# Kernel tuning notes

Measured on AMD Instinct MI355X. Metric: run time of the kernel, lower is better.

Reference implementation:

```python
import math
import jax, jax.numpy as jnp
from jax import lax

D_MODEL = 1024
BATCH = 4
SEQ = 4096
DEPTH = 4

N_MIXERS = 2
N_MLA = (DEPTH + 1) // 2
N_SSD = DEPTH // 2
N_SUB = 3
EPS = 1e-6

D_FF = 2816

MLA_HEADS = 16
Q_LORA = 384
KV_LORA = 256
QK_NOPE = 64
QK_ROPE = 32
QK_HEAD = QK_NOPE + QK_ROPE
V_HEAD = 64
MLA_A_DIM = Q_LORA + KV_LORA + QK_ROPE
ROPE_THETA = 10000.0
Q_BLOCK = 128
MAX_POS_OFFSET = 1024

SSD_EXPAND = 2
D_INNER = SSD_EXPAND * D_MODEL
SSD_HEAD_DIM = 64
SSD_HEADS = D_INNER // SSD_HEAD_DIM
SSD_GROUPS = 4
SSD_STATE = 128
CONV_WIDTH = 4
CHUNK = 128
CONV_DIM = D_INNER + 2 * SSD_GROUPS * SSD_STATE
IN_PROJ_DIM = 2 * D_INNER + 2 * SSD_GROUPS * SSD_STATE + SSD_HEADS
DT_MIN = 0.001
DT_MAX = 0.1


def rms_norm(x, gain):
    xf = x.astype(jnp.float32)
    y = xf * lax.rsqrt(jnp.mean(xf * xf, axis=-1, keepdims=True) + EPS)
    return (y * gain.astype(jnp.float32)).astype(x.dtype)


def modulate(x, gain, mod):
    return rms_norm(x, gain) * (1 + mod[:, None, 1]) + mod[:, None, 0]


def swiglu(h, w_gu, w_down):
    g, u = jnp.split(h @ w_gu, 2, axis=-1)
    return (jax.nn.silu(g) * u) @ w_down


def rope_tables(positions):
    inv = 1.0 / (ROPE_THETA ** (jnp.arange(0, QK_ROPE, 2, dtype=jnp.float32) / QK_ROPE))
    ang = positions.astype(jnp.float32)[..., None] * inv
    return jnp.cos(ang), jnp.sin(ang)


def apply_rope(x, cos, sin):
    x1, x2 = jnp.split(x, 2, axis=-1)
    cos = cos[:, :, None].astype(x.dtype)
    sin = sin[:, :, None].astype(x.dtype)
    return jnp.concatenate([x1 * cos - x2 * sin, x1 * sin + x2 * cos], axis=-1)


def causal_block_attention(q, k, v):
    Bn, S, H, Dh = q.shape
    Dv = v.shape[-1]
    nb = S // Q_BLOCK
    scale = Dh ** -0.5
    qb = q.reshape(Bn, nb, Q_BLOCK, H, Dh).transpose(1, 0, 3, 2, 4)
    kt = k.transpose(0, 2, 1, 3)
    vt = v.transpose(0, 2, 1, 3)
    k_pos = jnp.arange(S)

    def one_block(args):
        q_blk, i = args
        s = jnp.einsum('bhqd,bhkd->bhqk', q_blk, kt, preferred_element_type=jnp.float32) * scale
        q_pos = i * Q_BLOCK + jnp.arange(Q_BLOCK)
        s = jnp.where(k_pos[None, :] <= q_pos[:, None], s, -jnp.inf)
        p = jax.nn.softmax(s, axis=-1).astype(vt.dtype)
        return jnp.einsum('bhqk,bhkd->bhqd', p, vt)

    o = lax.map(one_block, (qb, jnp.arange(nb)))
    return o.transpose(1, 0, 3, 2, 4).reshape(Bn, S, H, Dv)


def mla_mixer(h, cos, sin, w_a, q_a_gain, kv_a_gain, w_qb, w_kvb, q_gain, k_gain, w_o):
    Bn, S, _ = h.shape
    q_lat, kv_lat, k_rope = jnp.split(h @ w_a, [Q_LORA, Q_LORA + KV_LORA], axis=-1)
    q = (rms_norm(q_lat, q_a_gain) @ w_qb).reshape(Bn, S, MLA_HEADS, QK_HEAD)
    kv = (rms_norm(kv_lat, kv_a_gain) @ w_kvb).reshape(Bn, S, MLA_HEADS, QK_NOPE + V_HEAD)
    k_nope, v = jnp.split(kv, [QK_NOPE], axis=-1)
    k_rope = jnp.broadcast_to(k_rope[:, :, None, :], (Bn, S, MLA_HEADS, QK_ROPE))
    k = jnp.concatenate([k_nope, k_rope], axis=-1)
    q = rms_norm(q, q_gain)
    k = rms_norm(k, k_gain)
    q = jnp.concatenate([q[..., :QK_NOPE], apply_rope(q[..., QK_NOPE:], cos, sin)], axis=-1)
    k = jnp.concatenate([k[..., :QK_NOPE], apply_rope(k[..., QK_NOPE:], cos, sin)], axis=-1)
    o = causal_block_attention(q, k, v)
    return o.reshape(Bn, S, MLA_HEADS * V_HEAD) @ w_o


def causal_depthwise_conv(u, w, b):
    out = lax.conv_general_dilated(
        u, w[:, None, :].astype(u.dtype), window_strides=(1,), padding=[(CONV_WIDTH - 1, 0)],
        dimension_numbers=('NWC', 'WIO', 'NWC'), feature_group_count=u.shape[-1])
    return out + b


def ssd_chunked_scan(x, dt, A, Bm, Cm):
    Bn, S, H, P = x.shape
    G, N = Bm.shape[2], Bm.shape[3]
    K = H // G
    nc = S // CHUNK
    f32 = jnp.float32
    xdt = (x.astype(f32) * dt[..., None]).reshape(Bn, nc, CHUNK, G, K, P)
    a = (dt * A).reshape(Bn, nc, CHUNK, G, K).transpose(0, 1, 3, 4, 2)
    Bc = Bm.astype(f32).reshape(Bn, nc, CHUNK, G, N)
    Cc = Cm.astype(f32).reshape(Bn, nc, CHUNK, G, N)
    a_cum = jnp.cumsum(a, axis=-1)
    seg = a_cum[..., :, None] - a_cum[..., None, :]
    causal = jnp.tril(jnp.ones((CHUNK, CHUNK), dtype=bool))
    decay_ls = jnp.exp(jnp.where(causal, seg, -jnp.inf))
    cb = jnp.einsum('bclgn,bcsgn->bcgls', Cc, Bc)
    y_diag = jnp.einsum('bcgls,bcgkls,bcsgkp->bclgkp', cb, decay_ls, xdt)
    decay_to_end = jnp.exp(a_cum[..., -1:] - a_cum)
    states = jnp.einsum('bclgn,bcgkl,bclgkp->bcgkpn', Bc, decay_to_end, xdt)
    chunk_decay = jnp.exp(a_cum[..., -1])

    def step(carry, inp):
        st, dec = inp
        return carry * dec[..., None, None] + st, carry

    init = jnp.zeros((Bn, G, K, P, N), f32)
    _, prev = lax.scan(step, init, (states.transpose(1, 0, 2, 3, 4, 5), chunk_decay.transpose(1, 0, 2, 3)))
    prev = prev.transpose(1, 0, 2, 3, 4, 5)
    y_off = jnp.einsum('bclgn,bcgkpn,bcgkl->bclgkp', Cc, prev, jnp.exp(a_cum))
    return (y_diag + y_off).reshape(Bn, S, H, P).astype(x.dtype)


def ssd_mixer(h, w_in, conv_w, conv_b, dt_bias, a_log, d_skip, norm_gain, w_out):
    Bn, S, _ = h.shape
    z, xbc, dt = jnp.split(h @ w_in, [D_INNER, D_INNER + CONV_DIM], axis=-1)
    xbc = jax.nn.silu(causal_depthwise_conv(xbc, conv_w, conv_b))
    xs, Bm, Cm = jnp.split(xbc, [D_INNER, D_INNER + SSD_GROUPS * SSD_STATE], axis=-1)
    xs = xs.reshape(Bn, S, SSD_HEADS, SSD_HEAD_DIM)
    Bm = Bm.reshape(Bn, S, SSD_GROUPS, SSD_STATE)
    Cm = Cm.reshape(Bn, S, SSD_GROUPS, SSD_STATE)
    dt = jax.nn.softplus(dt.astype(jnp.float32) + dt_bias.astype(jnp.float32))
    A = -jnp.exp(a_log.astype(jnp.float32))
    y = ssd_chunked_scan(xs, dt, A, Bm, Cm)
    y = (y + d_skip[:, None] * xs).reshape(Bn, S, D_INNER)
    g = (y * jax.nn.silu(z)).reshape(Bn, S, SSD_GROUPS, D_INNER // SSD_GROUPS)
    g = rms_norm(g, norm_gain.reshape(SSD_GROUPS, D_INNER // SSD_GROUPS)).reshape(Bn, S, D_INNER)
    return g @ w_out


def setup_inputs(seed: int = 0) -> dict:
    key = jax.random.key(seed)
    ks = jax.random.split(key, 32)
    f32 = jnp.float32

    def nrm(k, shape, fan_in, mult=1.0):
        return jax.random.normal(k, shape, f32) * (mult * fan_in ** -0.5)

    def gain(k, shape):
        return 1.0 + 0.02 * jax.random.normal(k, shape, f32)

    x = jax.random.normal(ks[0], (BATCH, SEQ, D_MODEL), f32)
    c = jax.random.normal(ks[1], (BATCH, D_MODEL), f32)
    positions = (jax.random.randint(ks[2], (BATCH, 1), 0, MAX_POS_OFFSET, dtype=jnp.int32)
                 + jnp.arange(SEQ, dtype=jnp.int32)[None, :])
    norm_gain = gain(ks[3], (DEPTH, N_SUB, D_MODEL))
    ada_w = nrm(ks[4], (DEPTH, D_MODEL, N_SUB * 3 * D_MODEL), D_MODEL, 0.5)
    ada_b = 0.02 * jax.random.normal(ks[5], (DEPTH, N_SUB * 3 * D_MODEL), f32)
    ffn_w_gu = nrm(ks[6], (DEPTH, 2, D_MODEL, 2 * D_FF), D_MODEL)
    ffn_w_down = nrm(ks[7], (DEPTH, 2, D_FF, D_MODEL), D_FF)
    mla_w_a = nrm(ks[8], (N_MLA, D_MODEL, MLA_A_DIM), D_MODEL)
    mla_q_a_gain = gain(ks[9], (N_MLA, Q_LORA))
    mla_kv_a_gain = gain(ks[10], (N_MLA, KV_LORA))
    mla_w_qb = nrm(ks[11], (N_MLA, Q_LORA, MLA_HEADS * QK_HEAD), Q_LORA)
    mla_w_kvb = nrm(ks[12], (N_MLA, KV_LORA, MLA_HEADS * (QK_NOPE + V_HEAD)), KV_LORA)
    mla_q_gain = gain(ks[13], (N_MLA, QK_HEAD))
    mla_k_gain = gain(ks[14], (N_MLA, QK_HEAD))
    mla_w_o = nrm(ks[15], (N_MLA, MLA_HEADS * V_HEAD, D_MODEL), MLA_HEADS * V_HEAD)
    ssd_w_in = nrm(ks[16], (N_SSD, D_MODEL, IN_PROJ_DIM), D_MODEL)
    ssd_conv_w = nrm(ks[17], (N_SSD, CONV_WIDTH, CONV_DIM), CONV_WIDTH)
    ssd_conv_b = 0.02 * jax.random.normal(ks[18], (N_SSD, CONV_DIM), f32)
    dt0 = jnp.exp(jax.random.uniform(ks[19], (N_SSD, SSD_HEADS), f32, math.log(DT_MIN), math.log(DT_MAX)))
    ssd_dt_bias = dt0 + jnp.log(-jnp.expm1(-dt0))
    ssd_a_log = jnp.log(jax.random.uniform(ks[20], (N_SSD, SSD_HEADS), f32, 1.0, 16.0))
    ssd_d = gain(ks[21], (N_SSD, SSD_HEADS))
    ssd_norm_gain = gain(ks[22], (N_SSD, D_INNER))
    ssd_w_out = nrm(ks[23], (N_SSD, D_INNER, D_MODEL), D_INNER)
    return {
        'x': x, 'c': c, 'positions': positions,
        'norm_gain': norm_gain, 'ada_w': ada_w, 'ada_b': ada_b,
        'ffn_w_gu': ffn_w_gu, 'ffn_w_down': ffn_w_down,
        'mla_w_a': mla_w_a, 'mla_q_a_gain': mla_q_a_gain, 'mla_kv_a_gain': mla_kv_a_gain,
        'mla_w_qb': mla_w_qb, 'mla_w_kvb': mla_w_kvb, 'mla_q_gain': mla_q_gain,
        'mla_k_gain': mla_k_gain, 'mla_w_o': mla_w_o,
        'ssd_w_in': ssd_w_in, 'ssd_conv_w': ssd_conv_w, 'ssd_conv_b': ssd_conv_b,
        'ssd_dt_bias': ssd_dt_bias, 'ssd_a_log': ssd_a_log, 'ssd_d': ssd_d,
        'ssd_norm_gain': ssd_norm_gain, 'ssd_w_out': ssd_w_out,
    }


def reference(x, c, positions, norm_gain, ada_w, ada_b, ffn_w_gu, ffn_w_down,
              mla_w_a, mla_q_a_gain, mla_kv_a_gain, mla_w_qb, mla_w_kvb, mla_q_gain,
              mla_k_gain, mla_w_o, ssd_w_in, ssd_conv_w, ssd_conv_b, ssd_dt_bias,
              ssd_a_log, ssd_d, ssd_norm_gain, ssd_w_out):
    Bn = x.shape[0]
    cos, sin = rope_tables(positions)
    mods = jnp.einsum('bd,lde->lbe', jax.nn.silu(c), ada_w) + ada_b[:, None, :]
    mods = mods.reshape(DEPTH, Bn, N_SUB, 3, D_MODEL)
    for i in range(DEPTH):
        m = mods[i]
        j = i // N_MIXERS
        h = modulate(x, norm_gain[i, 0], m[:, 0])
        x = x + 0.5 * m[:, None, 0, 2] * swiglu(h, ffn_w_gu[i, 0], ffn_w_down[i, 0])
        h = modulate(x, norm_gain[i, 1], m[:, 1])
        if i % N_MIXERS == 0:
            y = mla_mixer(h, cos, sin, mla_w_a[j], mla_q_a_gain[j], mla_kv_a_gain[j], mla_w_qb[j],
                          mla_w_kvb[j], mla_q_gain[j], mla_k_gain[j], mla_w_o[j])
        else:
            y = ssd_mixer(h, ssd_w_in[j], ssd_conv_w[j], ssd_conv_b[j], ssd_dt_bias[j], ssd_a_log[j],
                          ssd_d[j], ssd_norm_gain[j], ssd_w_out[j])
        x = x + m[:, None, 1, 2] * y
        h = modulate(x, norm_gain[i, 2], m[:, 2])
        x = x + 0.5 * m[:, None, 2, 2] * swiglu(h, ffn_w_gu[i, 1], ffn_w_down[i, 1])
    return x
```

## Files before the change

kernel.hip:

```cpp
#include <hip/hip_runtime.h>
#include <hip/hip_cooperative_groups.h>
#include <cstdio>
#include <cstdint>
#include <cmath>
namespace cg = cooperative_groups;

#define LAS __attribute__((address_space(3)))
#define DI __device__ __forceinline__
typedef unsigned short bf16_t;
typedef short bf16x8 __attribute__((ext_vector_type(8)));
typedef short s16x4 __attribute__((ext_vector_type(4)));
typedef float f32x4 __attribute__((ext_vector_type(4)));
typedef float f32x2 __attribute__((ext_vector_type(2)));
typedef float f32x16 __attribute__((ext_vector_type(16)));
typedef unsigned u32x4 __attribute__((ext_vector_type(4)));
typedef unsigned u32x2 __attribute__((ext_vector_type(2)));
typedef __bf16 bf16x2_t __attribute__((ext_vector_type(2)));
typedef LAS unsigned char* ldsp;

constexpr int DM = 1024, NBATCH = 4, SEQ = 4096, T = NBATCH * SEQ, DEPTH = 4;
constexpr int DFF = 2816;
constexpr int HEADS = 16, QL = 384, KVL = 256, QKH = 96, ADIM = 672, ADIMP = 768;
constexpr int DIN = 2048, SSDH = 32, INP = 5152, INPP = 5376, ZXW = 5120, CONVD = 3072;
constexpr float EPS = 1e-6f;
// ... 126 lines not shown
    bf16_t* O; int ldc; int nbf; float* dt;
    DI void operator()(const f32x4 (&acc)[2][2][4][2], const Unit& u, int wr, int wc, int fr, int fq) const {
        const int row0 = u.pm * BM + wr * 64 + fr; const int c0 = u.pn * BM + wc * 32 + 8 * fq;
#pragma unroll
        for (int ai = 0; ai < 2; ++ai)
#pragma unroll
            for (int m = 0; m < 4; ++m) { const int row = row0 + ai * HALF + m * 16;
#pragma unroll
                for (int bj = 0; bj < 2; ++bj) { const int c = c0 + bj * HALF; const f32x4 v0 = acc[ai][bj][m][0], v1 = acc[ai][bj][m][1];
                    if (c < nbf) { u32x4 w; w.x = pk2(v0[0], v0[1]); w.y = pk2(v0[2], v0[3]); w.z = pk2(v1[0], v1[1]); w.w = pk2(v1[2], v1[3]);
                        *(u32x4*)(O + (size_t)row * ldc + c) = w; }
                    else if (dt != nullptr && c < nbf + 32) { float* d = dt + (size_t)row * 32 + (c - nbf); *(f32x4*)d = v0; *(f32x4*)(d + 4) = v1; } } }
    }
};
struct EpiRes {
    static constexpr bool PERM = false;
    const float* xin; float* xout; const float* gate; bf16_t* xb; const float* gain_n; const float* mods_n; float* slots; unsigned* cnt; float gs; int fused; unsigned expect; int pad_;
    DI void operator()(f32x4 (&acc)[2][2][4][2], const Unit& u, int wr, int wc, int fr, int fq) const {
        const int col0 = u.pn * BM + wc * 32 + 4 * fq; const float* g = gate + (size_t)(u.pm >> 4) * 9216;
        {
            f32x4 gv[2][2];
#pragma unroll
            for (int bj = 0; bj < 2; ++bj)
#pragma unroll
                for (int n = 0; n < 2; ++n) gv[bj][n] = *(const f32x4*)(g + col0 + bj * HALF + n * 16) * gs;
#pragma unroll
            for (int ai = 0; ai < 2; ++ai)
#pragma unroll
                for (int m = 0; m < 4; ++m) { const int row = u.pm * BM + ai * HALF + wr * 64 + m * 16 + fr; const size_t off = (size_t)row * DM + col0;
                    float sq = 0.f;
#pragma unroll
                    for (int bj = 0; bj < 2; ++bj)
#pragma unroll
                        for (int n = 0; n < 2; ++n) { const f32x4 xi = *(const f32x4*)(xin + off + bj * HALF + n * 16);
                            const f32x4 o = xi + gv[bj][n] * acc[ai][bj][m][n];
                            if (!fused) *(f32x4*)(xout + off + bj * HALF + n * 16) = o;
                            acc[ai][bj][m][n] = o;
                            sq += (o[0] * o[0] + o[1] * o[1]) + (o[2] * o[2] + o[3] * o[3]); }
                    if (fused) { sq += __shfl_xor(sq, 16); sq += __shfl_xor(sq, 32);
                        if (fq == 0) __hip_atomic_store(slots + (size_t)row * 16 + u.pn * 4 + wc, sq, __ATOMIC_RELAXED, __HIP_MEMORY_SCOPE_AGENT); }
                    if (m & 1) asm volatile("" ::: "memory"); }
        }
        if (!fused) return;
        asm volatile("s_waitcnt vmcnt(0)" ::: "memory");
        unsigned* c = cnt + 64 * u.pm;
        if (fr == 0 && fq == 0) __hip_atomic_fetch_add(c, 1u, __ATOMIC_RELAXED, __HIP_MEMORY_SCOPE_AGENT);
#pragma unroll
        for (int ai = 0; ai < 2; ++ai)
#pragma unroll
            for (int m = 0; m < 4; ++m) { const size_t off = (size_t)(u.pm * BM + ai * HALF + wr * 64 + m * 16 + fr) * DM + col0;
#pragma unroll
                for (int bj = 0; bj < 2; ++bj)
#pragma unroll
                    for (int n = 0; n < 2; ++n) *(f32x4*)(xout + off + bj * HALF + n * 16) = acc[ai][bj][m][n]; }
        if (fr == 0 && fq == 0) {
            unsigned it = 0;
            while (__hip_atomic_load(c, __ATOMIC_RELAXED, __HIP_MEMORY_SCOPE_AGENT) < expect && ++it < (1u << 21)) __builtin_amdgcn_s_sleep(2);
        }
        asm volatile("" ::: "memory");
        const float* sh = mods_n + (size_t)(u.pm >> 4) * 9216;
        f32x4 gsc[2][2], shv[2][2];
#pragma unroll
        for (int bj = 0; bj < 2; ++bj)
#pragma unroll
            for (int n = 0; n < 2; ++n) { const int c4 = col0 + bj * HALF + n * 16;
                gsc[bj][n] = *(const f32x4*)(gain_n + c4) * (*(const f32x4*)(sh + 1024 + c4) + 1.0f); shv[bj][n] = *(const f32x4*)(sh + c4); }
#pragma unroll
        for (int ai = 0; ai < 2; ++ai)
#pragma unroll
            for (int m = 0; m < 4; ++m) { const int row = u.pm * BM + ai * HALF + wr * 64 + m * 16 + fr; const size_t off = (size_t)row * DM + col0;
                const float* sp = slots + (size_t)row * 16 + 4 * fq;
                float t = (__hip_atomic_load(sp, __ATOMIC_RELAXED, __HIP_MEMORY_SCOPE_AGENT) + __hip_atomic_load(sp + 1, __ATOMIC_RELAXED, __HIP_MEMORY_SCOPE_AGENT))
                        + (__hip_atomic_load(sp + 2, __ATOMIC_RELAXED, __HIP_MEMORY_SCOPE_AGENT) + __hip_atomic_load(sp + 3, __ATOMIC_RELAXED, __HIP_MEMORY_SCOPE_AGENT));
                t += __shfl_xor(t, 16); t += __shfl_xor(t, 32);
                const float rs = rsqrtf(t * (1.0f / DM) + EPS);
#pragma unroll
                for (int bj = 0; bj < 2; ++bj)
#pragma unroll
                    for (int n = 0; n < 2; ++n) { const f32x4 hv = acc[ai][bj][m][n] * rs * gsc[bj][n] + shv[bj][n];
                        u32x2 w; w.x = pk2(hv[0], hv[1]); w.y = pk2(hv[2], hv[3]); *(u32x2*)(xb + off + bj * HALF + n * 16) = w; } }
    }
};

template <class Epi, bool ALIGN_EPI = true>
DI void gemm_phase(ldsp lds, const Gemm g, const StaticOrder S, const Epi E) {
    const int tid = opaque_tid(), wid = __builtin_amdgcn_readfirstlane(tid >> 6), lane = tid & 63, wr = wid >> 2, wc = wid & 3, fr = lane & 15, fq = lane >> 4;
    const int K = g.K, nt = K / BK, lda = g.lda;
    unsigned voffA[2], voffB[2];
#pragma unroll
    for (int i = 0; i < 2; ++i) { int R, C; stage_rc(tid * 16 + i * 8192, R, C); const int Rb = Epi::PERM ? ((R & ~31) + perm32(R & 31)) : R;
        voffA[i] = (unsigned)(R * lda + C) * 2u; voffB[i] = (unsigned)(Rb * K + C) * 2u; }
    const size_t kstep = (size_t)(BK * 2);
    const size_t hstepA = (size_t)HALF * lda * 2, hstepB = (size_t)HALF * K * 2;
    const size_t tstepA = 2 * hstepA, tstepB = 2 * hstepB;
    const unsigned ldsw = (unsigned)wid * 1024u;
    const int aoff = lds_byte(wr * 64 + fr, fq * 8), boff = lds_byte(wc * 32 + fr, fq * 8);
#define PG8_SA(b, h) (((b) * 2 + (h)) * HTB)
#define PG8_SB(b, h) ((4 + (b) * 2 + (h)) * HTB)
#define PG8_STAGE(bufoff, gbase, voff) do { _Pragma("unroll") for (int _i = 0; _i < 2; ++_i) \
        __builtin_amdgcn_global_load_lds((const unsigned*)((const char*)(gbase) + (voff)[_i]), (LAS unsigned*)(lds + (bufoff) + ldsw + _i * 8192), 16, 0, 0); } while (0)
#define PG8_LDA(dst, b, h) do { _Pragma("unroll") for (int m = 0; m < 4; ++m) _Pragma("unroll") for (int k = 0; k < 2; ++k) dst[m][k] = *(const LAS bf16x8*)(lds + PG8_SA(b, h) + aoff + m * 2048 + k * 1024); } while (0)
#define PG8_LDB(dst, b, h) do { _Pragma("unroll") for (int n = 0; n < 2; ++n) _Pragma("unroll") for (int k = 0; k < 2; ++k) dst[n][k] = *(const LAS bf16x8*)(lds + PG8_SB(b, h) + boff + n * 2048 + k * 1024); } while (0)
#define PG8_MMA(ai, bj, At, Bt) do { __builtin_amdgcn_s_setprio(1); _Pragma("unroll") for (int m = 0; m < 4; ++m) _Pragma("unroll") for (int n = 0; n < 2; ++n) _Pragma("unroll") for (int k = 0; k < 2; ++k) \
        acc[ai][bj][m][n] = __builtin_amdgcn_mfma_f32_16x16x32_bf16(Bt[n][k], At[m][k], acc[ai][bj][m][n], 0, 0, 0); __builtin_amdgcn_s_setprio(0); } while (0)
#define PG8_WAIT_V(n) asm volatile("s_waitcnt vmcnt(" #n ")" ::: "memory")
#define PG8_WAIT_L(n) asm volatile("s_waitcnt lgkmcnt(" #n ")" ::: "memory")
#define PG8_BAR __builtin_amdgcn_s_barrier()
#define PG8_SCHED __builtin_amdgcn_sched_barrier(0)
    Unit cur, nxt; int ui = 0;
    if (!S.next(0, cur)) return;
    f32x4 acc[2][2][4][2];
#pragma unroll
    for (int a = 0; a < 2; ++a)
#pragma unroll
        for (int b = 0; b < 2; ++b)
#pragma unroll
            for (int m = 0; m < 4; ++m)
#pragma unroll
                for (int n = 0; n < 2; ++n) acc[a][b][m][n] = (f32x4){0.f, 0.f, 0.f, 0.f};
    bf16x8 At[4][2], B0[2][2], B1[2][2];
    const char* cA = (const char*)g.A + (size_t)cur.pm * tstepA; const char* cB = (const char*)g.Bt + (size_t)cur.pn * tstepB;
    PG8_STAGE(PG8_SB(0, 0), cB, voffB); PG8_STAGE(PG8_SB(0, 1), cB + hstepB, voffB); PG8_STAGE(PG8_SA(0, 0), cA, voffA); PG8_STAGE(PG8_SA(0, 1), cA + hstepA, voffA);
    if (wr == 1) PG8_BAR;
    PG8_WAIT_V(2); PG8_BAR;
    PG8_STAGE(PG8_SB(1, 0), cB + kstep, voffB); PG8_STAGE(PG8_SA(1, 0), cA + kstep, voffA); PG8_STAGE(PG8_SB(1, 1), cB + hstepB + kstep, voffB);
    PG8_WAIT_V(6); PG8_BAR;
    for (;;) {
        const bool has_next = S.next(ui + 1, nxt);
        const char* nA = has_next ? (const char*)g.A + (size_t)nxt.pm * tstepA : cA; const char* nB = has_next ? (const char*)g.Bt + (size_t)nxt.pn * tstepB : cB;
        for (int t = 0; t < nt; t += 2) {
            const bool last = (t == nt - 2);
            const char* a1 = cA + (size_t)(t + 1) * kstep;
            const char* a2 = last ? nA : cA + (size_t)(t + 2) * kstep; const char* b2 = last ? nB : cB + (size_t)(t + 2) * kstep;
            const char* a3 = a2 + kstep; const char* b3 = b2 + kstep;
            PG8_LDB(B0, 0, 0); PG8_LDB(B1, 0, 1); PG8_SCHED; PG8_LDA(At, 0, 0); PG8_STAGE(PG8_SA(1, 1), a1 + hstepA, voffA);
            PG8_WAIT_V(8); PG8_WAIT_L(0); PG8_BAR; PG8_MMA(0, 0, At, B0); PG8_MMA(0, 1, At, B1); PG8_BAR; PG8_SCHED;
            PG8_LDA(At, 0, 1); PG8_STAGE(PG8_SB(0, 0), b2, voffB); PG8_STAGE(PG8_SB(0, 1), b2 + hstepB, voffB); PG8_STAGE(PG8_SA(0, 0), a2, voffA);
            PG8_WAIT_V(8); PG8_WAIT_L(0); PG8_BAR; PG8_MMA(1, 0, At, B0); PG8_MMA(1, 1, At, B1); PG8_BAR; PG8_SCHED;
            PG8_LDB(B0, 1, 0); PG8_LDB(B1, 1, 1); PG8_SCHED; PG8_LDA(At, 1, 0); PG8_STAGE(PG8_SA(0, 1), a2 + hstepA, voffA);
            PG8_WAIT_V(8); PG8_WAIT_L(0); PG8_BAR; PG8_MMA(0, 0, At, B0); PG8_MMA(0, 1, At, B1); PG8_BAR; PG8_SCHED;
            PG8_LDA(At, 1, 1); PG8_STAGE(PG8_SB(1, 0), b3, voffB); PG8_STAGE(PG8_SB(1, 1), b3 + hstepB, voffB); PG8_STAGE(PG8_SA(1, 0), a3, voffA);
            PG8_WAIT_V(8); PG8_WAIT_L(0); PG8_BAR; PG8_MMA(1, 0, At, B0); PG8_MMA(1, 1, At, B1); PG8_BAR; PG8_SCHED;
        }
        if constexpr (ALIGN_EPI) { if (wr == 0) PG8_BAR; }
        E(acc, cur, wr, wc, fr, fq);
        if (!has_next) break;
#pragma unroll
        for (int a = 0; a < 2; ++a)
#pragma unroll
            for (int b = 0; b < 2; ++b)
#pragma unroll
                for (int m = 0; m < 4; ++m)
#pragma unroll
                    for (int n = 0; n < 2; ++n) acc[a][b][m][n] = (f32x4){0.f, 0.f, 0.f, 0.f};
        cur = nxt; cA = nA; cB = nB; ++ui;
        if constexpr (ALIGN_EPI) { if (wr == 1) PG8_BAR; }
    }
    PG8_WAIT_V(0);
    if constexpr (!ALIGN_EPI) { if (wr == 0) PG8_BAR; }
    PG8_BAR;
#undef PG8_SA
#undef PG8_SB
#undef PG8_STAGE
#undef PG8_LDA
#undef PG8_LDB
#undef PG8_MMA
#undef PG8_WAIT_V
#undef PG8_WAIT_L
#undef PG8_BAR
#undef PG8_SCHED
}
}

DI void cvt_item(const float* W, int K, int N, bf16_t* WT, const float* kgain, int half, LAS float* scr, int item, int lane) {
    const int nblk = N / 32, kb = item / nblk, nb = item % nblk, k0 = 64 * kb, n0 = 32 * nb;
    const int kq = lane >> 3, nq = lane & 7;
    f32x4 v[8];
#pragma unroll
    for (int i = 0; i < 8; ++i) v[i] = *(const f32x4*)(W + (size_t)(k0 + 8 * i + kq) * N + n0 + 4 * nq);
#pragma unroll
    for (int i = 0; i < 8; ++i) { const int kk = 8 * i + kq; const float gk = kgain ? kgain[k0 + kk] : 1.0f;
        LAS float* d = scr + kk * 33 + 4 * nq; d[0] = v[i][0] * gk; d[1] = v[i][1] * gk; d[2] = v[i][2] * gk; d[3] = v[i][3] * gk; }
    asm volatile("s_waitcnt lgkmcnt(0)" ::: "memory");
    const int c = lane & 7;
#pragma unroll
    for (int j = 0; j < 4; ++j) { const int n = (lane >> 3) + 8 * j; const LAS float* s = scr + (8 * c) * 33 + n;
        u32x4 o; o.x = pk2(s[0 * 33], s[1 * 33]); o.y = pk2(s[2 * 33], s[3 * 33]); o.z = pk2(s[4 * 33], s[5 * 33]); o.w = pk2(s[6 * 33], s[7 * 33]);
        const int ns = n0 + n; const int nd = half ? (ns < half ? 2 * ns : 2 * (ns - half) + 1) : ns;
        *(u32x4*)(WT + (size_t)nd * K + k0 + 8 * c) = o; }
    asm volatile("s_waitcnt lgkmcnt(0)" ::: "memory");
}

DI void phase0(PPtr p, ldsp lds, int tid, int wave, int lane) {
    LAS float* sc = (LAS float*)lds;
    LAS float* red = (LAS float*)(lds + 16384);
    LAS float* red2 = (LAS float*)(lds + 16384 + 32768);
    for (int i = tid; i < 4096; i += 512) { const float v = p->c[i]; sc[i] = v / (1.0f + __expf(-v)); }
    __syncthreads();
    float* mods = (float*)(p->ws + WS_MODS);
    const int cgp = tid & 7, ks = tid >> 3;
    for (int item = blockIdx.x; item < 1152; item += gridDim.x) {
        const int ge0 = item * 32, l = ge0 / 9216, e0 = ge0 % 9216;
        const float* W = p->ada_w + (size_t)l * 1024 * 9216 + e0 + 4 * cgp;
        f32x4 acc[4];
#pragma unroll
        for (int b = 0; b < 4; ++b) acc[b] = (f32x4){0.f, 0.f, 0.f, 0.f};
        f32x4 wv[16];
#pragma unroll
        for (int kk = 0; kk < 16; ++kk) wv[kk] = *(const f32x4*)(W + (size_t)(ks * 16 + kk) * 9216);
#pragma unroll
        for (int kk = 0; kk < 16; ++kk) { const int k = ks * 16 + kk;
#pragma unroll
            for (int b = 0; b < 4; ++b) acc[b] += wv[kk] * sc[b * 1024 + k]; }
#pragma unroll
        for (int b = 0; b < 4; ++b) *(LAS f32x4*)(red + ks * 128 + b * 32 + 4 * cgp) = acc[b];
        __syncthreads();
        { const int oc = tid & 127, part = tid >> 7; float s = 0.f;
#pragma unroll
          for (int j = 0; j < 16; ++j) s += red[(part * 16 + j) * 128 + oc];
          red2[part * 128 + oc] = s; }
        __syncthreads();
        if (tid < 128) { const float s = (red2[tid] + red2[128 + tid]) + (red2[256 + tid] + red2[384 + tid]);
            const int b = tid >> 5, col = tid & 31;
            mods[(size_t)(l * 4 + b) * 9216 + e0 + col] = s + p->ada_b[l * 9216 + e0 + col]; }
    }
    LAS float* scr = (LAS float*)(lds + 65536 + wave * 8448);
    const int gw = blockIdx.x * 8 + wave, ngw = gridDim.x * 8;
    constexpr int I_GU = 16 * 176, I_DN = 44 * 32, I_A = 16 * 21, I_QB = 6 * 48, I_KVB = 4 * 64, I_O = 16 * 32, I_IN = 16 * 161, I_OUT = 32 * 32;
    constexpr int NITEMS = 8 * I_GU + 8 * I_DN + 2 * (I_A + I_QB + I_KVB + I_O + I_IN + I_OUT);
    for (int it = gw; it < NITEMS; it += ngw) {
        int r = it; const float* src; bf16_t* dst; const float* kg = nullptr; int K, N, half = 0, li, m;
        if (r < 8 * I_GU) { m = r / I_GU; li = r % I_GU; K = 1024; N = 5632; half = 2816; src = p->ffn_w_gu + (size_t)m * 1024 * 5632; dst = (bf16_t*)(p->ws + WS_WGU + m * SZ_WGU); }
        else if ((r -= 8 * I_GU) < 8 * I_DN) { m = r / I_DN; li = r % I_DN; K = 2816; N = 1024; src = p->ffn_w_down + (size_t)m * 2816 * 1024; dst = (bf16_t*)(p->ws + WS_WDN + m * SZ_WDN); }
        else if ((r -= 8 * I_DN) < 2 * I_A) { m = r / I_A; li = r % I_A; K = 1024; N = ADIM; src = p->mla_w_a + (size_t)m * 1024 * ADIM; dst = (bf16_t*)(p->ws + WS_WA + m * SZ_WA); }
        else if ((r -= 2 * I_A) < 2 * I_QB) { m = r / I_QB; li = r % I_QB; K = 384; N = 1536; src = p->mla_w_qb + (size_t)m * 384 * 1536; dst = (bf16_t*)(p->ws + WS_WQB + m * SZ_WQB); kg = p->mla_q_a_gain + m * 384; }
        else if ((r -= 2 * I_QB) < 2 * I_KVB) { m = r / I_KVB; li = r % I_KVB; K = 256; N = 2048; src = p->mla_w_kvb + (size_t)m * 256 * 2048; dst = (bf16_t*)(p->ws + WS_WKVB + m * SZ_WKVB); kg = p->mla_kv_a_gain + m * 256; }
        else if ((r -= 2 * I_KVB) < 2 * I_O) { m = r / I_O; li = r % I_O; K = 1024; N = 1024; src = p->mla_w_o + (size_t)m * 1024 * 1024; dst = (bf16_t*)(p->ws + WS_WO + m * SZ_WO); }
        else if ((r -= 2 * I_O) < 2 * I_IN) { m = r / I_IN; li = r % I_IN; K = 1024; N = INP; src = p->ssd_w_in + (size_t)m * 1024 * INP; dst = (bf16_t*)(p->ws + WS_WIN + m * SZ_WIN); }
        else { r -= 2 * I_IN; m = r / I_OUT; li = r % I_OUT; K = 2048; N = 1024; src = p->ssd_w_out + (size_t)m * 2048 * 1024; dst = (bf16_t*)(p->ws + WS_WOUT + m * SZ_WOUT); kg = p->ssd_norm_gain + m * 2048; }
        cvt_item(src, K, N, dst, kg, half, scr, li, lane);
    }
    constexpr int PA = (ADIMP - ADIM) * 1024 * 2 / 16, PI = (INPP - INP) * 1024 * 2 / 16;
// ... 452 lines not shown
        for (int rr = 0; rr < 2; ++rr)
#pragma unroll
            for (int jg = 0; jg < 4; ++jg) { const int c = 8 * (lane + 64 * jg);
                yv[rr][jg] = *(const u32x4*)(Y + (size_t)(t0 + rr) * DIN + c); zv[rr][jg] = *(const u32x4*)(zx + (size_t)(t0 + rr) * ZXW + c); }
#pragma unroll
        for (int rr = 0; rr < 2; ++rr)
#pragma unroll
            for (int jg = 0; jg < 4; ++jg) {
                const int c = 8 * (lane + 64 * jg);
                float v[8]; float ss = 0.f;
#pragma unroll
                for (int i = 0; i < 4; ++i) { v[2 * i] = bflo(yv[rr][jg][i]) * silu_f(bflo(zv[rr][jg][i])); v[2 * i + 1] = bfhi(yv[rr][jg][i]) * silu_f(bfhi(zv[rr][jg][i])); ss += v[2 * i] * v[2 * i] + v[2 * i + 1] * v[2 * i + 1]; }
                const float rs = rsqrtf(wave_sum(ss) * (1.0f / 512.0f) + EPS);
                u32x4 w;
#pragma unroll
                for (int i = 0; i < 4; ++i) w[i] = pk2(v[2 * i] * rs, v[2 * i + 1] * rs);
                *(u32x4*)(gn + (size_t)(t0 + rr) * DIN + c) = w;
            }
    }
}

#define XB_TMO      128
#define XB_XCNT(j)  (256  + 64 * (j))
#define XB_XSUB(j)  (1280 + 64 * (j))
#define XB_XGEN(j)  (2304 + 64 * (j))
#define XB_TOP      3328
#define XB_TOPGEN   3392
#define XCD_BAR_WORDS 3456
#define XB_SPIN_CAP (1u << 22)
DI unsigned xb_ld(unsigned* p)              { return __hip_atomic_load(p, __ATOMIC_RELAXED, __HIP_MEMORY_SCOPE_AGENT); }
DI unsigned xb_add(unsigned* p, unsigned v) { return __hip_atomic_fetch_add(p, v, __ATOMIC_RELAXED, __HIP_MEMORY_SCOPE_AGENT); }
DI unsigned xb_xcc_id() { return (unsigned)__builtin_amdgcn_s_getreg((3 << 11) | 20) & 0xFu; }
#define XB_SPIN(cond, bar) do { unsigned _sp = 0; while (cond) { __builtin_amdgcn_s_sleep(1); \
    if ((++_sp & 255u) == 0u) { if (xb_ld(&(bar)[XB_TMO])) break; if (_sp > XB_SPIN_CAP) { atomicAdd(&(bar)[XB_TMO], 1u); break; } } } } while (0)
struct XcdBarrier { unsigned* bar; unsigned x; volatile LAS unsigned* st; };
DI XcdBarrier xcd_barrier_post(unsigned* bar, volatile LAS unsigned* st) {
    XcdBarrier b; b.bar = bar; b.x = xb_xcc_id(); b.st = st;
    if (threadIdx.x == 0) (void)xb_add(&bar[XB_XCNT(b.x)], 1u);
    return b;
}
DI void xcd_barrier_complete(unsigned* bar, unsigned x, unsigned& nloc, unsigned& nx) {
    const unsigned G = gridDim.x * gridDim.y * gridDim.z;
    unsigned sum, cnt, mine, sp = 0u;
    for (;;) {
        sum = 0u; cnt = 0u; mine = 0u;
#pragma unroll
        for (unsigned j = 0; j < 16; ++j) { const unsigned c = xb_ld(&bar[XB_XCNT(j)]); sum += c; cnt += (c > 0u) ? 1u : 0u; mine = (j == x) ? c : mine; }
        if (sum == G) break;
        __builtin_amdgcn_s_sleep(1);
        if ((++sp & 255u) == 0u) { if (xb_ld(&bar[XB_TMO])) break; if (sp > XB_SPIN_CAP) { atomicAdd(&bar[XB_TMO], 1u); break; } }
    }
    nloc = mine > 0u ? mine : 1u; nx = cnt > 0u ? cnt : 1u;
}
DI void xcd_barrier(unsigned* bar_, volatile LAS unsigned* st_) {
    XcdBarrier b; b.bar = bar_; b.st = st_; b.x = 0;
    asm volatile("s_waitcnt vmcnt(0)" ::: "memory");
    __syncthreads();
    if (threadIdx.x == 0) {
        unsigned* bar = b.bar; b.x = xb_xcc_id();
        __builtin_amdgcn_s_waitcnt(0);
        unsigned nloc = b.st[0], nx = b.st[1];
        if (nloc == 0u) { xcd_barrier_complete(bar, b.x, nloc, nx); b.st[0] = nloc; b.st[1] = nx; }
        const unsigned old = xb_add(&bar[XB_XSUB(b.x)], 1u);
        const unsigned gen = old / nloc;
        if (old + 1u == (gen + 1u) * nloc) {
            __builtin_amdgcn_fence(__ATOMIC_RELEASE, "agent");
            asm volatile("s_waitcnt vmcnt(0)" ::: "memory");
            const unsigned og = xb_add(&bar[XB_TOP], 1u);
            const unsigned tg = og / nx;
            if (og + 1u == (tg + 1u) * nx) xb_add(&bar[XB_TOPGEN], 1u);
            else XB_SPIN(xb_ld(&bar[XB_TOPGEN]) == tg, bar);
            __builtin_amdgcn_fence(__ATOMIC_ACQUIRE, "agent");
            xb_add(&bar[XB_XGEN(b.x)], 1u);
            asm volatile("s_waitcnt vmcnt(0)" ::: "memory");
        } else {
            XB_SPIN(xb_ld(&bar[XB_XGEN(b.x)]) == gen, bar);
            __builtin_amdgcn_fence(__ATOMIC_ACQUIRE, "agent");
            asm volatile("s_waitcnt vmcnt(0)" ::: "memory");
        }
    }
    __syncthreads();
}

__global__ void __launch_bounds__(512, 2) mega_fwd(Params pv) {
    extern __shared__ __attribute__((aligned(16))) unsigned char lds_raw[];
    ldsp lds = (ldsp)lds_raw;
    PPtr p = (PPtr)__builtin_amdgcn_kernarg_segment_ptr();
    cg::grid_group grid = cg::this_grid();
    constexpr int BAR_LDS_OFF = LDS_BYTES - 64;
    if (threadIdx.x < 16) ((LAS unsigned*)(lds + BAR_LDS_OFF))[threadIdx.x] = 0u;
    __syncthreads();
    (void)xcd_barrier_post((unsigned*)(p->ws + WS_CTL), (volatile LAS unsigned*)(lds + BAR_LDS_OFF));
#define GRID_SYNC() do { FRESH(p); xcd_barrier((unsigned*)(p->ws + WS_CTL), (volatile LAS unsigned*)(lds + BAR_LDS_OFF)); FRESH(p); } while (0)
#define mods ((const float*)(p->ws + WS_MODS))
#define hbuf ((bf16_t*)(p->ws + WS_H))

    { PHASE_IDS(); phase0(p, lds, tid, wave, lane); }
    if (p->out == nullptr) grid.sync();
    GRID_SYNC();

#pragma unroll 1
    for (int layer = 0; layer < DEPTH; ++layer) {
        const int j = layer >> 1;
#pragma unroll 1
        for (int sub = 0; sub < 3; ++sub) {
            const float* xin = (layer == 0 && sub == 0) ? p->x : p->out;
            const float* mods_ls = mods + (size_t)(layer * 36 + sub * 3) * 1024;
            const int qs = layer * 3 + sub;
            const bool fuse_norm = FUSE_NORM && (gridDim.x == 256);
            if (qs == 0 || !fuse_norm) {
                { PHASE_IDS(); norm_phase(xin, p->norm_gain + (size_t)(layer * 3 + sub) * DM, mods_ls, hbuf, wave, lane); }
                GRID_SYNC();
            }
            pg8::Gemm rg; float gs;
            if (sub != 1) {
                const int fi = layer * 2 + (sub == 2 ? 1 : 0);
                pg8::Gemm g{hbuf, (const bf16_t*)(p->ws + WS_WGU + fi * SZ_WGU), T, 2 * DFF, DM, DM};
                pg8::StaticOrder S; S.init(T, 2 * DFF, gridDim.x, opaque_bid());
                pg8::EpiSwiGLU E{(bf16_t*)(p->ws + WS_ACT)};
                REP(1) { pg8::gemm_phase<pg8::EpiSwiGLU>(lds, g, S, E);
                GRID_SYNC(); }
                rg = pg8::Gemm{(const bf16_t*)(p->ws + WS_ACT), (const bf16_t*)(p->ws + WS_WDN + fi * SZ_WDN), T, DM, DFF, DFF}; gs = 0.5f;
            } else {
                const bool mla = (layer & 1) == 0;
                const int nrounds = mla ? 2 : 1;
#pragma unroll 1
                for (int round = 0; round < nrounds; ++round) REP(32) {
                    const int njobs = (mla && round == 1) ? 2 : 1;
#pragma unroll 1
                    for (int job = 0; job < njobs; ++job) {
                        pg8::Gemm g; pg8::EpiStore E;
                        if (!mla) { g = pg8::Gemm{hbuf, (const bf16_t*)(p->ws + WS_WIN + j * SZ_WIN), T, ZXW, DM, DM}; E = pg8::EpiStore{(bf16_t*)(p->ws + WS_ZX), ZXW, ZXW, nullptr}; }
                        else if (round == 0) { g = pg8::Gemm{hbuf, (const bf16_t*)(p->ws + WS_WA + j * SZ_WA), T, ADIMP, DM, DM}; E = pg8::EpiStore{(bf16_t*)(p->ws + WS_AOUT), ADIMP, ADIMP, nullptr}; }
                        else if (job == 0) { g = pg8::Gemm{(const bf16_t*)(p->ws + WS_AOUT), (const bf16_t*)(p->ws + WS_WQB + j * SZ_WQB), T, 1536, QL, ADIMP}; E = pg8::EpiStore{(bf16_t*)(p->ws + WS_QRAW), 1536, 1536, nullptr}; }
                        else { g = pg8::Gemm{(const bf16_t*)(p->ws + WS_AOUT) + QL, (const bf16_t*)(p->ws + WS_WKVB + j * SZ_WKVB), T, 2048, KVL, ADIMP}; E = pg8::EpiStore{(bf16_t*)(p->ws + WS_KVRAW), 2048, 2048, nullptr}; }
                        pg8::StaticOrder S; S.init(T, g.N, gridDim.x, opaque_bid());
                        pg8::gemm_phase<pg8::EpiStore>(lds, g, S, E);
                    }
                    GRID_SYNC();
                }
                if (mla) {
                    REP(16) { { PHASE_IDS(); mla_finalize(p, j, lds, tid, wave, lane); }
                    GRID_SYNC(); }
                    REP(2) { { PHASE_IDS(); attn_phase(p, j, lds, tid, wave, lane); }
                    GRID_SYNC(); }
                    rg = pg8::Gemm{(const bf16_t*)(p->ws + WS_O), (const bf16_t*)(p->ws + WS_WO + j * SZ_WO), T, DM, DM, DM}; gs = 1.0f;
                } else {
                    REP(16) { { PHASE_IDS(); conv_phase(p, j, lds, tid); }
                    GRID_SYNC(); }
                    REP(4) { { PHASE_IDS(); scan_phase(p, j, lds, tid, wave, lane); }
                    GRID_SYNC(); }
                    REP(16) { { PHASE_IDS(); gatenorm_phase(p, wave, lane); }
                    GRID_SYNC(); }
                    rg = pg8::Gemm{(const bf16_t*)(p->ws + WS_GN), (const bf16_t*)(p->ws + WS_WOUT + j * SZ_WOUT), T, DM, DIN, DIN}; gs = 1.0f;
                }
            }
            {
                pg8::StaticOrder S; S.init(T, DM, gridDim.x, opaque_bid());
                const bool has_next = qs < 11; const int qn = has_next ? qs + 1 : 0, ln = qn / 3, sn = qn % 3;
                pg8::EpiRes E{xin, p->out, mods_ls + 2048, hbuf, p->norm_gain + (size_t)qn * DM, mods + (size_t)(ln * 36 + sn * 3) * 1024,
                              (float*)(p->ws + WS_ROWSS), (unsigned*)(p->ws + WS_CTL) + 8192, gs, (has_next && fuse_norm) ? 1 : 0, 32u * (unsigned)(qs + 1), 0};
                pg8::gemm_phase<pg8::EpiRes, false>(lds, rg, S, E);
            }
            if (qs < 11) GRID_SYNC();
        }
    }
}

extern "C" void kernel_launch(void* const* d_in, const int* in_sizes, int n_in, void* d_out, int out_size, void* d_ws, size_t ws_size, hipStream_t stream) {
    static int grid = 0;
    if (grid == 0) {
        if (n_in != 24 || out_size != T * DM || ws_size < WS_END) { fprintf(stderr, "kernel_launch: unexpected shapes (n_in %d, out %d, ws %zu, need %zu)\n", n_in, out_size, ws_size, (size_t)WS_END); grid = -1; return; }
        int dev = 0, cus = 0, per_cu = 0;
        (void)hipGetDevice(&dev);
        (void)hipDeviceGetAttribute(&cus, hipDeviceAttributeMultiprocessorCount, dev);
        (void)hipFuncSetAttribute((const void*)mega_fwd, hipFuncAttributeMaxDynamicSharedMemorySize, LDS_BYTES);
        (void)hipOccupancyMaxActiveBlocksPerMultiprocessor(&per_cu, (const void*)mega_fwd, 512, LDS_BYTES);
        if (per_cu < 1) { fprintf(stderr, "kernel_launch: occupancy query says %d blocks per CU\n", per_cu); per_cu = 1; }
        (void)hipGetLastError();
        grid = cus;
    }
    if (grid < 0) return;
    (void)hipMemsetAsync((unsigned char*)d_ws + WS_CTL, 0, FUSE_NORM ? 65536 : 16384, stream);
    Params hp{};
        hp.x = (const float*)d_in[0]; hp.c = (const float*)d_in[1]; hp.pos = (const int*)d_in[2];
    hp.norm_gain = (const float*)d_in[3]; hp.ada_w = (const float*)d_in[4]; hp.ada_b = (const float*)d_in[5];
    hp.ffn_w_gu = (const float*)d_in[6]; hp.ffn_w_down = (const float*)d_in[7];
    hp.mla_w_a = (const float*)d_in[8]; hp.mla_q_a_gain = (const float*)d_in[9]; hp.mla_kv_a_gain = (const float*)d_in[10];
    hp.mla_w_qb = (const float*)d_in[11]; hp.mla_w_kvb = (const float*)d_in[12]; hp.mla_q_gain = (const float*)d_in[13];
    hp.mla_k_gain = (const float*)d_in[14]; hp.mla_w_o = (const float*)d_in[15];
    hp.ssd_w_in = (const float*)d_in[16]; hp.ssd_conv_w = (const float*)d_in[17]; hp.ssd_conv_b = (const float*)d_in[18];
    hp.ssd_dt_bias = (const float*)d_in[19]; hp.ssd_a_log = (const float*)d_in[20]; hp.ssd_d = (const float*)d_in[21];
    hp.ssd_norm_gain = (const float*)d_in[22]; hp.ssd_w_out = (const float*)d_in[23];
    hp.out = (float*)d_out; hp.ws = (unsigned char*)d_ws;
    void* args[] = {&hp};
    hipError_t e = hipLaunchCooperativeKernel((const void*)mega_fwd, dim3(grid), dim3(512), args, LDS_BYTES, stream);
    if (e != hipSuccess) fprintf(stderr, "kernel_launch: cooperative launch failed: %s (grid %d)\n", hipGetErrorString(e), grid);
}
```

Measured before the change: 4.636 ms.

## Replace grid-wide syncs with per-XCD group barriers around FFN phases

```diff
diff --git a/kernel.hip b/kernel.hip
--- a/kernel.hip
+++ b/kernel.hip
@@ -232,7 +232,7 @@
     }
 };
 
-template <class Epi, bool ALIGN_EPI = true>
+template <class Epi>
 DI void gemm_phase(ldsp lds, const Gemm g, const StaticOrder S, const Epi E) {
     const int tid = opaque_tid(), wid = __builtin_amdgcn_readfirstlane(tid >> 6), lane = tid & 63, wr = wid >> 2, wc = wid & 3, fr = lane & 15, fq = lane >> 4;
     const int K = g.K, nt = K / BK, lda = g.lda;
@@ -292,7 +292,7 @@
             PG8_LDA(At, 1, 1); PG8_STAGE(PG8_SB(1, 0), b3, voffB); PG8_STAGE(PG8_SB(1, 1), b3 + hstepB, voffB); PG8_STAGE(PG8_SA(1, 0), a3, voffA);
             PG8_WAIT_V(8); PG8_WAIT_L(0); PG8_BAR; PG8_MMA(1, 0, At, B0); PG8_MMA(1, 1, At, B1); PG8_BAR; PG8_SCHED;
         }
-        if constexpr (ALIGN_EPI) { if (wr == 0) PG8_BAR; }
+        if (wr == 0) PG8_BAR;
         E(acc, cur, wr, wc, fr, fq);
         if (!has_next) break;
 #pragma unroll
@@ -304,10 +304,9 @@
 #pragma unroll
                     for (int n = 0; n < 2; ++n) acc[a][b][m][n] = (f32x4){0.f, 0.f, 0.f, 0.f};
         cur = nxt; cA = nA; cB = nB; ++ui;
-        if constexpr (ALIGN_EPI) { if (wr == 1) PG8_BAR; }
+        if (wr == 1) PG8_BAR;
     }
     PG8_WAIT_V(0);
-    if constexpr (!ALIGN_EPI) { if (wr == 0) PG8_BAR; }
     PG8_BAR;
 #undef PG8_SA
 #undef PG8_SB
@@ -926,6 +925,23 @@
     __syncthreads();
 }
 
+DI void grp_barrier(unsigned* ctl) {
+    asm volatile("s_waitcnt vmcnt(0)" ::: "memory");
+    __syncthreads();
+    if (threadIdx.x == 0) {
+        const unsigned g = blockIdx.x & 7u, nmemb = gridDim.x >> 3;
+        unsigned* cnt = ctl + 8192 + 64 * g; unsigned* genw = ctl + 8192 + 64 * (8 + g);
+        __builtin_amdgcn_fence(__ATOMIC_RELEASE, "agent");
+        asm volatile("s_waitcnt vmcnt(0)" ::: "memory");
+        const unsigned old = xb_add(cnt, 1u), gen = old / nmemb;
+        if (old + 1u == (gen + 1u) * nmemb) xb_add(genw, 1u);
+        else { unsigned sp = 0; while (xb_ld(genw) == gen && ++sp < (1u << 22)) __builtin_amdgcn_s_sleep(1); }
+        __builtin_amdgcn_fence(__ATOMIC_ACQUIRE, "agent");
+        asm volatile("s_waitcnt vmcnt(0)" ::: "memory");
+    }
+    __syncthreads();
+}
+
 __global__ void __launch_bounds__(512, 2) mega_fwd(Params pv) {
     extern __shared__ __attribute__((aligned(16))) unsigned char lds_raw[];
     ldsp lds = (ldsp)lds_raw;
@@ -936,6 +952,7 @@
     __syncthreads();
     (void)xcd_barrier_post((unsigned*)(p->ws + WS_CTL), (volatile LAS unsigned*)(lds + BAR_LDS_OFF));
 #define GRID_SYNC() do { FRESH(p); xcd_barrier((unsigned*)(p->ws + WS_CTL), (volatile LAS unsigned*)(lds + BAR_LDS_OFF)); FRESH(p); } while (0)
+#define GROUP_SYNC() do { if (gridDim.x == 256) { FRESH(p); grp_barrier((unsigned*)(p->ws + WS_CTL)); FRESH(p); } else GRID_SYNC(); } while (0)
 #define mods ((const float*)(p->ws + WS_MODS))
 #define hbuf ((bf16_t*)(p->ws + WS_H))
 
@@ -954,7 +971,7 @@
             const bool fuse_norm = FUSE_NORM && (gridDim.x == 256);
             if (qs == 0 || !fuse_norm) {
                 { PHASE_IDS(); norm_phase(xin, p->norm_gain + (size_t)(layer * 3 + sub) * DM, mods_ls, hbuf, wave, lane); }
-                GRID_SYNC();
+                if (sub != 1) GROUP_SYNC(); else GRID_SYNC();
             }
             pg8::Gemm rg; float gs;
             if (sub != 1) {
@@ -963,7 +980,7 @@
                 pg8::StaticOrder S; S.init(T, 2 * DFF, gridDim.x, opaque_bid());
                 pg8::EpiSwiGLU E{(bf16_t*)(p->ws + WS_ACT)};
                 REP(1) { pg8::gemm_phase<pg8::EpiSwiGLU>(lds, g, S, E);
-                GRID_SYNC(); }
+                GROUP_SYNC(); }
                 rg = pg8::Gemm{(const bf16_t*)(p->ws + WS_ACT), (const bf16_t*)(p->ws + WS_WDN + fi * SZ_WDN), T, DM, DFF, DFF}; gs = 0.5f;
             } else {
                 const bool mla = (layer & 1) == 0;
@@ -1004,9 +1021,9 @@
                 const bool has_next = qs < 11; const int qn = has_next ? qs + 1 : 0, ln = qn / 3, sn = qn % 3;
                 pg8::EpiRes E{xin, p->out, mods_ls + 2048, hbuf, p->norm_gain + (size_t)qn * DM, mods + (size_t)(ln * 36 + sn * 3) * 1024,
                               (float*)(p->ws + WS_ROWSS), (unsigned*)(p->ws + WS_CTL) + 8192, gs, (has_next && fuse_norm) ? 1 : 0, 32u * (unsigned)(qs + 1), 0};
-                pg8::gemm_phase<pg8::EpiRes, false>(lds, rg, S, E);
-            }
-            if (qs < 11) GRID_SYNC();
+                pg8::gemm_phase<pg8::EpiRes>(lds, rg, S, E);
+            }
+            if (qs < 11) GROUP_SYNC();
         }
     }
 }
@@ -1025,7 +1042,7 @@
         grid = cus;
     }
     if (grid < 0) return;
-    (void)hipMemsetAsync((unsigned char*)d_ws + WS_CTL, 0, FUSE_NORM ? 65536 : 16384, stream);
+    (void)hipMemsetAsync((unsigned char*)d_ws + WS_CTL, 0, 65536, stream);
     Params hp{};
         hp.x = (const float*)d_in[0]; hp.c = (const float*)d_in[1]; hp.pos = (const int*)d_in[2];
     hp.norm_gain = (const float*)d_in[3]; hp.ada_w = (const float*)d_in[4]; hp.ada_b = (const float*)d_in[5];
```

Result: no change. 4.627 ms (-0.2%).
